# Performance work log

Hardware: AMD Instinct MI355X
Metric: run time of the kernel (lower is better)

The kernel has to match this reference:

```python
"""Hybrid decoder block: parallel gated token mixers (short gated convolution + RWKV-7 time mixing)
merged by per-channel sigmoid gates, product-key expert retrieval (PEER) channel mixer,
Gemma-3n-style per-layer input embeddings, pre-RMSNorm, final RMSNorm.

Inputs:  x (BATCH, SEQ, D_MODEL) float32, p (DEPTH, BATCH, SEQ, PLE_DIM) float32, plus
         per-layer parameters stacked along a leading DEPTH axis.
Output:  (BATCH, SEQ, D_MODEL).
All mixing is causal: position t reads positions <= t only.
"""
import jax, jax.numpy as jnp
from jax import lax

D_MODEL = 1024
BATCH = 8
SEQ = 8192
DEPTH = 1

CONV_DIM = 512
CONV_K = 3
RWKV_HEADS = 8
RWKV_HEAD_DIM = 64
RWKV_DIM = RWKV_HEADS * RWKV_HEAD_DIM
DECAY_RANK = 64
ICLR_RANK = 64
GATE_RANK = 128
DECAY_SCALE = 0.6065306597126334
GN_EPS = 64e-5
CONV_PROJ = 3 * CONV_DIM
RWKV_PROJ = 3 * RWKV_DIM + DECAY_RANK + ICLR_RANK + GATE_RANK
GATE_PROJ = 2 * D_MODEL
IN_PROJ = CONV_PROJ + RWKV_PROJ + GATE_PROJ
PEER_HEADS = 8
PEER_NKEYS = 128
PEER_EXPERTS = PEER_NKEYS * PEER_NKEYS
PEER_QDIM = 256
PEER_HALF = PEER_QDIM // 2
PEER_TOPK = 16
PEER_TOKEN_BLOCK = 128
PLE_DIM = 256
NORM_EPS = 1e-6


def rmsnorm(x, g):
    xf = x.astype(jnp.float32)
    y = xf * lax.rsqrt(jnp.mean(xf * xf, axis=-1, keepdims=True) + NORM_EPS)
    return y.astype(x.dtype) * g


def short_conv_mixer(z, conv_w, conv_b):
    gate_b, gate_c, x_in = jnp.split(z, 3, axis=-1)
    u = gate_c * x_in
    y = lax.conv_general_dilated(u, conv_w[:, None, :], window_strides=(1,), padding=[(CONV_K - 1, 0)],
                                 dimension_numbers=('NWC', 'WIO', 'NWC'), feature_group_count=CONV_DIM)
    return gate_b * (y + conv_b)


def rwkv7_scan(r, w, k, v, kk, a):
    bsz, _, nh, nd = r.shape
    xs = tuple(jnp.moveaxis(t, 1, 0) for t in (r, w, k, v, kk, a))

    def step(S, inp):
        r_t, w_t, k_t, v_t, kk_t, a_t = inp
        s_kk = jnp.einsum('bhvk,bhk->bhv', S, kk_t)
        S = (S * w_t[:, :, None, :] - s_kk[..., None] * (kk_t * a_t)[:, :, None, :]
             + v_t[..., None] * k_t[:, :, None, :])
        return S, jnp.einsum('bhvk,bhk->bhv', S, r_t)

    s0 = jnp.zeros((bsz, nh, nd, nd), jnp.float32)
    _, ys = lax.scan(step, s0, xs)
    return jnp.moveaxis(ys, 0, 1)


def rwkv7_mixer(z, shift_mu, w0, w_up, a0, a_up, g_up, k_k, k_a, r_k, ln_g, ln_b):
    bsz, seq, _ = z.shape
    f32 = jnp.float32
    z_prev = jnp.pad(z, ((0, 0), (1, 0), (0, 0)))[:, :-1]
    z = z + shift_mu * (z_prev - z)
    r, k, v, wd, ad, gd = jnp.split(
        z, [RWKV_DIM, 2 * RWKV_DIM, 3 * RWKV_DIM, 3 * RWKV_DIM + DECAY_RANK,
            3 * RWKV_DIM + DECAY_RANK + ICLR_RANK], axis=-1)
    d = (w0 + jnp.tanh(wd) @ w_up).astype(f32)
    decay = jnp.exp(-DECAY_SCALE * jax.nn.sigmoid(d))
    a = jax.nn.sigmoid(a0 + ad @ a_up)
    g = jax.nn.sigmoid(gd) @ g_up
    heads = lambda t: t.reshape(bsz, seq, RWKV_HEADS, RWKV_HEAD_DIM).astype(f32)
    kk = heads(k * k_k)
    kk = kk * lax.rsqrt(jnp.sum(kk * kk, axis=-1, keepdims=True) + 1e-12)
    k = k * (1.0 + (a - 1.0) * k_a)
    rh, kh, vh, ah, wh = heads(r), heads(k), heads(v), heads(a), heads(decay)
    y = rwkv7_scan(rh, wh, kh, vh, kk, ah)
    mu = jnp.mean(y, axis=-1, keepdims=True)
    var = jnp.mean(jnp.square(y - mu), axis=-1, keepdims=True)
    y = ((y - mu) * lax.rsqrt(var + GN_EPS)).reshape(bsz, seq, RWKV_DIM) * ln_g + ln_b
    bonus = jnp.sum(rh * kh * r_k.astype(f32), axis=-1, keepdims=True) * vh
    y = (y + bonus.reshape(bsz, seq, RWKV_DIM)) * g
    return y.astype(z.dtype)


def peer_ffn(u, wq, subkeys, tab_u, tab_v):
    bsz, seq, dm = u.shape
    blocks = u.reshape(-1, PEER_TOKEN_BLOCK, dm)

    def one_block(xb):
        tb = xb.shape[0]
        q = (xb @ wq).reshape(tb, PEER_HEADS, 2, PEER_HALF)
        s = jnp.einsum('thcd,hcnd->thcn', q, subkeys)
        sv, si = lax.top_k(s, PEER_TOPK)
        cand_s = (sv[:, :, 0, :, None] + sv[:, :, 1, None, :]).reshape(tb, PEER_HEADS, PEER_TOPK * PEER_TOPK)
        cand_i = (si[:, :, 0, :, None] * PEER_NKEYS + si[:, :, 1, None, :]).reshape(tb, PEER_HEADS, PEER_TOPK * PEER_TOPK)
        top_s, pos = lax.top_k(cand_s, PEER_TOPK)
        idx = jnp.take_along_axis(cand_i, pos, axis=-1)
        gate = jax.nn.softmax(top_s.astype(jnp.float32), axis=-1).astype(xb.dtype)
        hid = jax.nn.gelu(jnp.einsum('td,thkd->thk', xb, tab_u[idx]))
        return jnp.einsum('thk,thkd->td', gate * hid, tab_v[idx])

    return lax.map(one_block, blocks).reshape(bsz, seq, dm)


def setup_inputs(seed: int = 0) -> dict:
    key = jax.random.key(seed)
    ks = iter(jax.random.split(key, 40))
    nrm = lambda shape, scale: jax.random.normal(next(ks), shape, jnp.float32) * scale
    L = DEPTH
    return {
        'x': nrm((BATCH, SEQ, D_MODEL), 1.0),
        'p': nrm((DEPTH, BATCH, SEQ, PLE_DIM), 1.0),
        'norm_mix_g': 1.0 + nrm((L, D_MODEL), 0.02),
        'w_in': nrm((L, D_MODEL, IN_PROJ), D_MODEL ** -0.5),
        'conv_w': nrm((L, CONV_K, CONV_DIM), CONV_K ** -0.5),
        'conv_b': nrm((L, CONV_DIM), 0.01),
        'shift_mu': jax.random.uniform(next(ks), (L, RWKV_PROJ), jnp.float32),
        'w0': nrm((L, RWKV_DIM), 0.5),
        'w_up': nrm((L, DECAY_RANK, RWKV_DIM), 0.5 * DECAY_RANK ** -0.5),
        'a0': nrm((L, RWKV_DIM), 0.5),
        'a_up': nrm((L, ICLR_RANK, RWKV_DIM), 0.5 * ICLR_RANK ** -0.5),
        'g_up': nrm((L, GATE_RANK, RWKV_DIM), GATE_RANK ** -0.5),
        'k_k': 0.85 + nrm((L, RWKV_DIM), 0.05),
        'k_a': 1.0 + nrm((L, RWKV_DIM), 0.05),
        'r_k': nrm((L, RWKV_HEADS, RWKV_HEAD_DIM), 0.1),
        'ln_x_g': 1.0 + nrm((L, RWKV_DIM), 0.02),
        'ln_x_b': nrm((L, RWKV_DIM), 0.01),
        'w_branch_a': nrm((L, CONV_DIM, D_MODEL), CONV_DIM ** -0.5),
        'w_branch_b': nrm((L, RWKV_DIM, D_MODEL), RWKV_DIM ** -0.5),
        'w_out': nrm((L, D_MODEL, D_MODEL), D_MODEL ** -0.5),
        'norm_ffn_g': 1.0 + nrm((L, D_MODEL), 0.02),
        'peer_wq': nrm((L, D_MODEL, PEER_HEADS * PEER_QDIM), D_MODEL ** -0.5),
        'peer_subkeys': nrm((L, PEER_HEADS, 2, PEER_NKEYS, PEER_HALF), PEER_HALF ** -0.5),
        'peer_u': nrm((L, PEER_EXPERTS, D_MODEL), D_MODEL ** -0.5),
        'peer_v': nrm((L, PEER_EXPERTS, D_MODEL), (PEER_HEADS * PEER_TOPK) ** -0.5),
        'norm_ple_g': 1.0 + nrm((L, D_MODEL), 0.02),
        'ple_gate_w': nrm((L, D_MODEL, D_MODEL), D_MODEL ** -0.5),
        'ple_proj_w': nrm((L, PLE_DIM, D_MODEL), PLE_DIM ** -0.5),
        'final_norm_g': 1.0 + nrm((D_MODEL,), 0.02),
    }


def reference(x, p, norm_mix_g, w_in, conv_w, conv_b, shift_mu, w0, w_up, a0, a_up, g_up,
              k_k, k_a, r_k, ln_x_g, ln_x_b, w_branch_a, w_branch_b, w_out, norm_ffn_g,
              peer_wq, peer_subkeys, peer_u, peer_v, norm_ple_g, ple_gate_w, ple_proj_w,
              final_norm_g):
    h = x
    for i in range(DEPTH):
        xn = rmsnorm(h, norm_mix_g[i])
        z = xn @ w_in[i]
        z_conv = z[..., :CONV_PROJ]
        z_rwkv = z[..., CONV_PROJ:CONV_PROJ + RWKV_PROJ]
        gate_a, gate_b = jnp.split(z[..., CONV_PROJ + RWKV_PROJ:], 2, axis=-1)
        y_a = short_conv_mixer(z_conv, conv_w[i], conv_b[i]) @ w_branch_a[i]
        y_b = rwkv7_mixer(z_rwkv, shift_mu[i], w0[i], w_up[i], a0[i], a_up[i], g_up[i],
                          k_k[i], k_a[i], r_k[i], ln_x_g[i], ln_x_b[i]) @ w_branch_b[i]
        merged = jax.nn.sigmoid(gate_a) * y_a + jax.nn.sigmoid(gate_b) * y_b
        h = h + merged @ w_out[i]
        h = h + peer_ffn(rmsnorm(h, norm_ffn_g[i]), peer_wq[i], peer_subkeys[i], peer_u[i], peer_v[i])
        ple_gate = jax.nn.sigmoid(rmsnorm(h, norm_ple_g[i]) @ ple_gate_w[i])
        h = h + ple_gate * (p[i] @ ple_proj_w[i])
    return rmsnorm(h, final_norm_g)
```

## Files before the change

### kernel.hip

```cpp
#include <hip/hip_runtime.h>
#include <hip/hip_cooperative_groups.h>
#include <cstdio>
namespace cg = cooperative_groups;

#ifndef REP_MASK
#define REP_MASK 0u
#endif
#ifndef ONE_LAUNCH
#define ONE_LAUNCH 1
#endif

#define LAS __attribute__((address_space(3)))
typedef _Float16 h16;
typedef _Float16 h16x8 __attribute__((ext_vector_type(8)));
typedef _Float16 h16x4 __attribute__((ext_vector_type(4)));
typedef _Float16 h16x2 __attribute__((ext_vector_type(2)));
typedef float f32x4 __attribute__((ext_vector_type(4)));
typedef float f32x2 __attribute__((ext_vector_type(2)));
typedef unsigned u32x4 __attribute__((ext_vector_type(4)));
typedef unsigned u32x2 __attribute__((ext_vector_type(2)));

constexpr int MTOK = 65536, DM = 1024, SEQ = 8192, NB = 8;
constexpr int NIN = 5376;
constexpr int NTHREADS = 512, NWAVES = 8, NBLK = 256;
// ... 37 lines not shown
constexpr size_t O_BD = O_ZC + 64 * MiB;
constexpr size_t O_GG = O_ZC + 128 * MiB;
constexpr size_t O_MERGED = O_ZC;
constexpr size_t O_H2B = O_ZC;
constexpr size_t O_PQ = O_ZR;
constexpr size_t O_SST = O_ZR + 64 * MiB;
constexpr size_t O_Y = O_ZR + 96 * MiB;
constexpr size_t O_YB = O_ZR + 160 * MiB;
constexpr size_t O_IDX = O_ZR;
constexpr size_t O_GATE = O_ZR + 16 * MiB;
constexpr size_t O_PP = O_ZR + 64 * MiB;
constexpr size_t O_SCORES = O_ZG;

struct Args {
    const float* in[29];
    float* out;
    unsigned char* ws;
    int ph_lo, ph_hi;
};

__device__ __forceinline__ int tid_() { int t = threadIdx.x; asm volatile("" : "+v"(t)); return t; }
__device__ __forceinline__ float sigmoidf_(float x) { return __builtin_amdgcn_rcpf(1.0f + __expf(-x)); }
template <int CTRL> __device__ __forceinline__ float dpp_(float v) { return __builtin_bit_cast(float, __builtin_amdgcn_update_dpp(0, __builtin_bit_cast(int, v), CTRL, 0xF, 0xF, true)); }
__device__ __forceinline__ float x32_(float v, int lane) { const auto r = __builtin_amdgcn_permlane32_swap(__builtin_bit_cast(unsigned, v), __builtin_bit_cast(unsigned, v), false, false); return __builtin_bit_cast(float, (lane & 32) ? r[0] : r[1]); }
__device__ __forceinline__ float x16_(float v, int lane) { const auto r = __builtin_amdgcn_permlane16_swap(__builtin_bit_cast(unsigned, v), __builtin_bit_cast(unsigned, v), false, false); return __builtin_bit_cast(float, (lane & 16) ? r[0] : r[1]); }
__device__ __forceinline__ float x8_(float v) { return dpp_<0x128>(v); }
__device__ __forceinline__ float xhm_(float v) { return dpp_<0x141>(v); }
__device__ __forceinline__ float wave_sum(float v) {
    const int lane = threadIdx.x & 63;
    v += dpp_<0xB1>(v); v += dpp_<0x4E>(v); v += dpp_<0x141>(v); v += dpp_<0x140>(v);
    v += x16_(v, lane); v += x32_(v, lane);
    return v;
}
__device__ __forceinline__ h16x8 pack8(f32x4 a, f32x4 b) {
    h16x8 r;
    r[0] = (h16)a[0]; r[1] = (h16)a[1]; r[2] = (h16)a[2]; r[3] = (h16)a[3];
    r[4] = (h16)b[0]; r[5] = (h16)b[1]; r[6] = (h16)b[2]; r[7] = (h16)b[3];
    return r;
}
__device__ __forceinline__ h16x4 pack4(f32x4 a) {
    h16x4 r; r[0] = (h16)a[0]; r[1] = (h16)a[1]; r[2] = (h16)a[2]; r[3] = (h16)a[3]; return r;
}

#define XB_TMO      128
#define XB_XCNT(j)  (256  + 64 * (j))
#define XB_XSUB(j)  (1280 + 64 * (j))
#define XB_XGEN(j)  (2304 + 64 * (j))
#define XB_TOP      3328
#define XB_TOPGEN   3392
#define XCD_BAR_WORDS 3456
#define XB_SPIN_CAP (1u << 18)

__device__ __forceinline__ unsigned xb_ld(unsigned* p)              { return __hip_atomic_load(p, __ATOMIC_RELAXED, __HIP_MEMORY_SCOPE_AGENT); }
__device__ __forceinline__ unsigned xb_add(unsigned* p, unsigned v) { return __hip_atomic_fetch_add(p, v, __ATOMIC_RELAXED, __HIP_MEMORY_SCOPE_AGENT); }
__device__ __forceinline__ unsigned xb_xcc_id() { return (unsigned)__builtin_amdgcn_s_getreg((3 << 11) | 20) & 0xFu; }
#define XB_SPIN(cond, bar) do { unsigned _sp = 0; while (cond) { __builtin_amdgcn_s_sleep(1); \
    if ((++_sp & 255u) == 0u) { if (xb_ld(&(bar)[XB_TMO])) break; if (_sp > XB_SPIN_CAP) { atomicAdd(&(bar)[XB_TMO], 1u); break; } } } } while (0)

struct XcdBarrier {
    unsigned* bar; unsigned x;
    volatile LAS unsigned* st;
};

__device__ __forceinline__ XcdBarrier xcd_barrier_post(unsigned* bar, volatile LAS unsigned* st) {
    XcdBarrier b; b.bar = bar; b.x = xb_xcc_id(); b.st = st;
    if (threadIdx.x == 0) (void)xb_add(&bar[XB_XCNT(b.x)], 1u);
// ... 151 lines not shown
#undef PG8_SCHED
}
}
using pg8::Unit;
typedef const f32x4 (&AccRef)[2][2][4][2];

#define EPI_LOOP_BEGIN \
    _Pragma("unroll") for (int ai = 0; ai < 2; ++ai) _Pragma("unroll") for (int m = 0; m < 4; ++m) { \
        const int row = u.pm * 256 + ai * 128 + wr * 64 + m * 16 + fr; \
        _Pragma("unroll") for (int bj = 0; bj < 2; ++bj) { \
            const int col = u.pn * 256 + bj * 128 + wc * 32 + 8 * fq; \
            const f32x4 v0 = acc[ai][bj][m][0], v1 = acc[ai][bj][m][1];
#define EPI_LOOP_END } }

struct EpiZ {
    h16 *zc, *zr, *zg;
    __device__ __forceinline__ void operator()(AccRef acc, const Unit& u, int wr, int wc, int fr, int fq) const {
        const int colt = u.pn * 256; h16* base; int ld, c0;
        if (colt < 1536) { base = zc; ld = 1536; c0 = colt; } else if (colt < 3328) { base = zr; ld = 1792; c0 = colt - 1536; } else { base = zg; ld = 2048; c0 = colt - 3328; }
        EPI_LOOP_BEGIN
            *(h16x8*)(base + (size_t)row * ld + (col - colt + c0)) = pack8(v0, v1);
        EPI_LOOP_END
    }
};
struct EpiF16 {
    h16* O; int ld;
    __device__ __forceinline__ void operator()(AccRef acc, const Unit& u, int wr, int wc, int fr, int fq) const {
        EPI_LOOP_BEGIN
            *(h16x8*)(O + (size_t)row * ld + col) = pack8(v0, v1);
        EPI_LOOP_END
    }
};
struct EpiYA {
    const h16* zg; float* tmp;
    __device__ __forceinline__ void operator()(AccRef acc, const Unit& u, int wr, int wc, int fr, int fq) const {
        EPI_LOOP_BEGIN
            const h16x8 gv = *(const h16x8*)(zg + (size_t)row * 2048 + col);
            f32x4 o0, o1;
#pragma unroll
            for (int j = 0; j < 4; ++j) { o0[j] = sigmoidf_((float)gv[j]) * v0[j]; o1[j] = sigmoidf_((float)gv[4 + j]) * v1[j]; }
            float* p = tmp + (size_t)row * 1024 + col;
            *(f32x4*)p = o0; *(f32x4*)(p + 4) = o1;
        EPI_LOOP_END
    }
};
struct EpiYB {
    const h16* zg; const float* tmp; h16* merged;
    __device__ __forceinline__ void operator()(AccRef acc, const Unit& u, int wr, int wc, int fr, int fq) const {
        EPI_LOOP_BEGIN
            const h16x8 gv = *(const h16x8*)(zg + (size_t)row * 2048 + 1024 + col);
            const float* p = tmp + (size_t)row * 1024 + col;
            f32x4 o0 = *(const f32x4*)p, o1 = *(const f32x4*)(p + 4);
#pragma unroll
            for (int j = 0; j < 4; ++j) { o0[j] += sigmoidf_((float)gv[j]) * v0[j]; o1[j] += sigmoidf_((float)gv[4 + j]) * v1[j]; }
            *(h16x8*)(merged + (size_t)row * 1024 + col) = pack8(o0, o1);
        EPI_LOOP_END
    }
};
struct EpiH1 {
    const float* x; float* out; h16* hb; float* part;
    __device__ __forceinline__ void operator()(AccRef acc, const Unit& u, int wr, int wc, int fr, int fq) const {
#pragma unroll
        for (int ai = 0; ai < 2; ++ai)
#pragma unroll
            for (int m = 0; m < 4; ++m) {
                const int row = u.pm * 256 + ai * 128 + wr * 64 + m * 16 + fr; float ss = 0.f;
#pragma unroll
                for (int bj = 0; bj < 2; ++bj) {
                    const int col = u.pn * 256 + bj * 128 + wc * 32 + 8 * fq;
                    const float* xp = x + (size_t)row * 1024 + col;
                    f32x4 o0 = *(const f32x4*)xp + acc[ai][bj][m][0], o1 = *(const f32x4*)(xp + 4) + acc[ai][bj][m][1];
                    float* op = out + (size_t)row * 1024 + col;
                    *(f32x4*)op = o0; *(f32x4*)(op + 4) = o1;
                    *(h16x8*)(hb + (size_t)row * 1024 + col) = pack8(o0, o1);
                    ss += (o0[0] * o0[0] + o0[1] * o0[1]) + (o0[2] * o0[2] + o0[3] * o0[3]) + (o1[0] * o1[0] + o1[1] * o1[1]) + (o1[2] * o1[2] + o1[3] * o1[3]);
                }
                ss += __shfl_xor(ss, 16); ss += __shfl_xor(ss, 32);
                if (fq == 0) part[(size_t)row * 16 + u.pn * 4 + wc] = ss;
            }
    }
};
struct EpiGate {
    float* out; const h16* pp; const float* rs2; float* part;
    __device__ __forceinline__ void operator()(AccRef acc, const Unit& u, int wr, int wc, int fr, int fq) const {
#pragma unroll
        for (int ai = 0; ai < 2; ++ai)
#pragma unroll
// ... 440 lines not shown
#pragma unroll
            for (int s2 = 0; s2 < t; ++s2) v -= T[s2] * GT[t * 36 + 16 + s2];
            T[t] = v; }
#pragma unroll
        for (int t = 0; t < 16; ++t) TM[r16 * 20 + t] = T[t];
        asm volatile("s_waitcnt lgkmcnt(0)" ::: "memory");
        float bcol[16];
#pragma unroll
        for (int s2 = 0; s2 < 16; ++s2) bcol[s2] = (s2 <= r16) ? GT[(16 + r16) * 36 + 16 + s2] : 0.f;
        h16x8 tb0, tb1, tp0, tp1;
#pragma unroll
        for (int r = 0; r < 16; ++r) { float s0 = 0.f, s1 = 0.f;
#pragma unroll
            for (int s2 = r; s2 < 16; ++s2) { const float tv = TM[r * 20 + s2]; s0 += tv * btil[s2]; s1 += tv * bcol[s2]; }
            s0 *= post;
            if (r < 8) { tb0[r] = (h16)s0; tp0[r] = (h16)s1; } else { tb1[r - 8] = (h16)s0; tp1[r - 8] = (h16)s1; } }
        { h16* bp = BD + e0 + ut_ov(lane, 0); *(h16x8*)bp = tb0; *(h16x8*)(bp + 8) = tb1; }
        if (lane < 16) {
            h16x8 a0, a1, p0, p1;
#pragma unroll
            for (int s2 = 0; s2 < 16; ++s2) { const float av = (s2 < ln) ? GT[ln * 36 + s2] : 0.f, pv = (s2 <= ln) ? GT[(16 + ln) * 36 + s2] : 0.f;
                if (s2 < 8) { a0[s2] = (h16)av; p0[s2] = (h16)pv; } else { a1[s2 - 8] = (h16)av; p1[s2 - 8] = (h16)pv; } }
            h16* ap = WD + e0 + (size_t)(lane >> 2) * 512 + (lane & 3) * 16;
            *(h16x8*)ap = a0; *(h16x8*)(ap + 8) = a1;
            *(h16x8*)(ap + 4 * 512) = p0; *(h16x8*)(ap + 4 * 512 + 8) = p1;
            *(h16x8*)(ap + 8 * 512) = tp0; *(h16x8*)(ap + 8 * 512 + 8) = tp1;
        }
        (WD + e0 + (size_t)12 * 512)[lane] = (h16)w16;
        asm volatile("s_waitcnt lgkmcnt(0)" ::: "memory");
    }
}
struct UtOps { u32x2 ka[2][2], rt[2][2], kt[4], tb[4], at, apt, tp, vb, w16[4]; };
struct UtRes { __amdgpu_buffer_rsrc_t kk, r, ks, bd, wd, vt, y; };
__device__ __forceinline__ __amdgpu_buffer_rsrc_t mkrsrc(const void* p) { return __builtin_amdgcn_make_buffer_rsrc((void*)p, 0, 0x7fffffff, 0x00020000); }
__device__ __forceinline__ void ut_load(UtOps& o, const UtRes& R, int so, unsigned offK, unsigned offT, unsigned offV, unsigned offF) {
#pragma unroll
    for (int ks = 0; ks < 2; ++ks)
#pragma unroll
        for (int p = 0; p < 2; ++p) { o.ka[ks][p] = __builtin_amdgcn_raw_buffer_load_b64(R.kk, offK + 64u * ks + 32u * p, so, 0); o.rt[ks][p] = __builtin_amdgcn_raw_buffer_load_b64(R.r, offK + 64u * ks + 32u * p, so, 0); }
#pragma unroll
    for (int kt = 0; kt < 4; ++kt) { o.kt[kt] = __builtin_amdgcn_raw_buffer_load_b64(R.ks, offT + 4096u * kt, so, 0); o.tb[kt] = __builtin_amdgcn_raw_buffer_load_b64(R.bd, offT + 4096u * kt, so, 0); }
    o.at = __builtin_amdgcn_raw_buffer_load_b64(R.wd, offT, so, 0); o.apt = __builtin_amdgcn_raw_buffer_load_b64(R.wd, offT + 4096u, so, 0); o.tp = __builtin_amdgcn_raw_buffer_load_b64(R.wd, offT + 8192u, so, 0);
    o.vb = __builtin_amdgcn_raw_buffer_load_b64(R.vt, offV, so, 0);
#pragma unroll
    for (int kt = 0; kt < 4; ++kt) o.w16[kt] = __builtin_amdgcn_raw_buffer_load_b64(R.wd, offF + 12u * 1024u + 32u * kt, so, 0);
}
__device__ __forceinline__ f32x4 h4f(u32x2 v) { const h16x4 h = __builtin_bit_cast(h16x4, v); return (f32x4){(float)h[0], (float)h[1], (float)h[2], (float)h[3]}; }
__device__ __forceinline__ h16x8 cat8(u32x2 lo, u32x2 hi) { u32x4 r; r[0] = lo[0]; r[1] = lo[1]; r[2] = hi[0]; r[3] = hi[1]; return __builtin_bit_cast(h16x8, r); }
__device__ __forceinline__ void ut_block(const UtOps& o, f32x4 (&S)[4], const UtRes& R, unsigned offY, int so) {
    const f32x4 zf = (f32x4){0.f, 0.f, 0.f, 0.f}; const u32x2 zu = (u32x2){0u, 0u};
    const h16x8 sb0 = pack8(S[0], S[1]), sb1 = pack8(S[2], S[3]);
    const h16x8 vb = cat8(o.vb, zu);
    f32x4 x1 = zf, y = zf;
    x1 = __builtin_amdgcn_mfma_f32_16x16x32_f16(cat8(o.ka[0][0], o.ka[0][1]), sb0, x1, 0, 0, 0); y = __builtin_amdgcn_mfma_f32_16x16x32_f16(cat8(o.rt[0][0], o.rt[0][1]), sb0, y, 0, 0, 0);
    x1 = __builtin_amdgcn_mfma_f32_16x16x32_f16(cat8(o.ka[1][0], o.ka[1][1]), sb1, x1, 0, 0, 0); y = __builtin_amdgcn_mfma_f32_16x16x32_f16(cat8(o.rt[1][0], o.rt[1][1]), sb1, y, 0, 0, 0);
    x1 = __builtin_amdgcn_mfma_f32_16x16x32_f16(cat8(o.at, zu), vb, x1, 0, 0, 0); y = __builtin_amdgcn_mfma_f32_16x16x32_f16(cat8(o.apt, zu), vb, y, 0, 0, 0);
    f32x4 St[4];
#pragma unroll
    for (int kt = 0; kt < 4; ++kt) St[kt] = __builtin_amdgcn_mfma_f32_16x16x32_f16(cat8(o.kt[kt], zu), vb, S[kt] * h4f(o.w16[kt]), 0, 0, 0);
    const h16x8 xb = pack8(-x1, zf);
    y = __builtin_amdgcn_mfma_f32_16x16x32_f16(cat8(o.tp, zu), xb, y, 0, 0, 0);
#pragma unroll
    for (int kt = 0; kt < 4; ++kt) S[kt] = __builtin_amdgcn_mfma_f32_16x16x32_f16(cat8(o.tb[kt], zu), xb, St[kt], 0, 0, 0);
#pragma unroll
    for (int rg = 0; rg < 4; ++rg) { const h16 hv = (h16)y[rg]; __builtin_amdgcn_raw_buffer_store_b16(__builtin_bit_cast(unsigned short, hv), R.y, offY + 1024u * rg, so, 0); }
}
__device__ __forceinline__ void phase_ut_seq(const Args& a, LAS unsigned char* lds) {
// ... 152 lines not shown
#pragma unroll
        for (int j = 0; j < 16; ++j) L[j] = 0u;
#pragma unroll
        for (int i = 0; i < 16; ++i)
#pragma unroll
            for (int j = 0; j < 16; ++j) if ((i + 1) * (j + 1) <= 16) ins16(L, (ord32(sv[0][i] + sv[1][j]) & ~255u) | (unsigned)(255 - (i * 16 + j)));
        float e[16]; float den = 0.f; const float mx = unord32(L[0] & ~255u) * rs;
        unsigned short id[16];
#pragma unroll
        for (int k = 0; k < 16; ++k) {
            const float v = unord32(L[k] & ~255u) * rs; e[k] = __expf(v - mx); den += e[k];
            const unsigned pos = 255u - (L[k] & 255u); const unsigned i = pos >> 4, j = pos & 15u;
            id[k] = (unsigned short)((unsigned)LI[i * 512 + tid] * 128u + (unsigned)LI[(16 + j) * 512 + tid]);
        }
        const float inv = __builtin_amdgcn_rcpf(den);
        u32x4 i0, i1;
        i0[0] = id[0] | (id[1] << 16); i0[1] = id[2] | (id[3] << 16); i0[2] = id[4] | (id[5] << 16); i0[3] = id[6] | (id[7] << 16);
        i1[0] = id[8] | (id[9] << 16); i1[1] = id[10] | (id[11] << 16); i1[2] = id[12] | (id[13] << 16); i1[3] = id[14] | (id[15] << 16);
        u32x4* ip = (u32x4*)(IDX + (size_t)task * 16); ip[0] = i0; ip[1] = i1;
        f32x4* gp = (f32x4*)(GATE + (size_t)task * 16);
#pragma unroll
        for (int k4 = 0; k4 < 4; ++k4) gp[k4] = (f32x4){e[4 * k4] * inv, e[4 * k4 + 1] * inv, e[4 * k4 + 2] * inv, e[4 * k4 + 3] * inv};
    }
}

__device__ __forceinline__ float gelu_tanh(float x) { const float u = 0.7978845608028654f * (x + 0.044715f * x * x * x); return 0.5f * x * (1.0f + tanhf_(u)); }
__device__ __forceinline__ unsigned xcc_id() { return (unsigned)__builtin_amdgcn_s_getreg((3 << 11) | 20) & 7u; }
constexpr int GA_TC = 32, GA_NCH = MTOK / GA_TC;
__device__ __forceinline__ void dec16(const u32x4 q, float (&o)[16]) {
#pragma unroll
    for (int w = 0; w < 4; ++w) { const f32x2 lo = __builtin_amdgcn_cvt_pk_f32_fp8((int)q[w], false), hi = __builtin_amdgcn_cvt_pk_f32_fp8((int)q[w], true);
        o[4 * w] = lo[0]; o[4 * w + 1] = lo[1]; o[4 * w + 2] = hi[0]; o[4 * w + 3] = hi[1]; }
}
struct GIdx { u32x4 a, b; };
__device__ __forceinline__ GIdx g_ldidx(const unsigned short* IDX, int t, int r8) { const u32x4* ip = (const u32x4*)(IDX + (size_t)t * 128 + 16 * r8); GIdx r; r.a = ip[0]; r.b = ip[1]; return r; }
__device__ __forceinline__ void g_issue8(const unsigned char* TBs, unsigned lo, const u32x4 ix, u32x4 (&q)[8]) {
#pragma unroll
    for (int i = 0; i < 8; ++i) { const unsigned w = ix[i >> 1]; const unsigned e = (i & 1) ? (w >> 16) : (w & 0xffffu); q[i] = *(const u32x4*)(TBs + (e * 128u + lo)); }
}
struct GSide { u32x4 a, b, c, d; };
template <int PH> __device__ __forceinline__ GSide g_ldside(const Args& a, int t, int j, int m, int r8) {
    GSide r;
    if (PH == 0) { const u32x4* xp = (const u32x4*)((const h16*)(a.ws + O_H1B) + (size_t)t * 1024 + 128 * j + 16 * m); r.a = xp[0]; r.b = xp[1]; r.c = r.a; r.d = r.b; }
    else { const u32x4* cp = (const u32x4*)((const float*)(a.ws + O_COEF) + (size_t)t * 128 + 16 * r8); r.a = cp[0]; r.b = cp[1]; r.c = cp[2]; r.d = cp[3]; }
    return r;
}
template <int PH, int HALF> __device__ __forceinline__ void g_half(u32x4 (&q)[8], const GSide& sd, float (&pa)[16]) {
    if (PH == 0) {
        float x[16];
#pragma unroll
        for (int k = 0; k < 8; ++k) { const h16x8 xa = __builtin_bit_cast(h16x8, sd.a), xb = __builtin_bit_cast(h16x8, sd.b); x[k] = (float)xa[k]; x[8 + k] = (float)xb[k]; }
#pragma unroll
        for (int i = 0; i < 8; ++i) { float d[16]; dec16(q[i], d); float s0 = 0.f, s1 = 0.f;
#pragma unroll
            for (int k = 0; k < 8; ++k) { s0 += x[2 * k] * d[2 * k]; s1 += x[2 * k + 1] * d[2 * k + 1]; }
            pa[8 * HALF + i] = s0 + s1; }
    } else {
#pragma unroll
        for (int i = 0; i < 8; ++i) { float d[16]; dec16(q[i], d);
            const float cf = __uint_as_float(HALF == 0 ? (i < 4 ? sd.a[i & 3] : sd.b[i & 3]) : (i < 4 ? sd.c[i & 3] : sd.d[i & 3]));
#pragma unroll
            for (int k = 0; k < 16; ++k) pa[k] += cf * d[k];
            if (i + 1 < 8) asm volatile("" : "+v"(q[i + 1][0]), "+v"(q[i + 1][1]), "+v"(q[i + 1][2]), "+v"(q[i + 1][3]));
        }
    }
}
template <int PH> __device__ __forceinline__ void g_finish(const Args& a, int t, int j, int lane, float (&p)[16]) {
    const int m = lane & 7, r8 = lane >> 3;
    float q8[8], q4[4], q2[2];
    if (PH == 0) {
#pragma unroll
        for (int i = 0; i < 8; ++i) { const float keep = (lane & 4) ? p[i + 8] : p[i], send = (lane & 4) ? p[i] : p[i + 8]; q8[i] = keep + xhm_(send); }
#pragma unroll
        for (int i = 0; i < 4; ++i) { const float keep = (lane & 2) ? q8[i + 4] : q8[i], send = (lane & 2) ? q8[i] : q8[i + 4]; q4[i] = keep + dpp_<0x4E>(send); }
#pragma unroll
        for (int i = 0; i < 2; ++i) { const float keep = (lane & 1) ? q4[i + 2] : q4[i], send = (lane & 1) ? q4[i] : q4[i + 2]; q2[i] = keep + dpp_<0xB1>(send); }
        *(f32x2*)((float*)(a.ws + O_PART) + ((size_t)j * MTOK + t) * 128 + 16 * r8 + 2 * m) = (f32x2){q2[0], q2[1]};
    } else {
#pragma unroll
        for (int i = 0; i < 8; ++i) { const float keep = (lane & 32) ? p[i + 8] : p[i], send = (lane & 32) ? p[i] : p[i + 8]; q8[i] = keep + x32_(send, lane); }
#pragma unroll
        for (int i = 0; i < 4; ++i) { const float keep = (lane & 16) ? q8[i + 4] : q8[i], send = (lane & 16) ? q8[i] : q8[i + 4]; q4[i] = keep + x16_(send, lane); }
#pragma unroll
        for (int i = 0; i < 2; ++i) { const float keep = (lane & 8) ? q4[i + 2] : q4[i], send = (lane & 8) ? q4[i] : q4[i + 2]; q2[i] = keep + x8_(send); }
        const int col = 128 * j + 16 * m + 2 * r8;
        float* op = a.out + (size_t)t * 1024 + col;
        f32x2 hv = *(const f32x2*)op; hv[0] += q2[0]; hv[1] += q2[1];
        *(f32x2*)op = hv;
        *(h16x2*)((h16*)(a.ws + O_H2B) + (size_t)t * 1024 + col) = (h16x2){(h16)hv[0], (h16)hv[1]};
        const float ss = wave_sum(hv[0] * hv[0] + hv[1] * hv[1]);
        if (lane == 0) ((float*)(a.ws + O_SS2))[(size_t)t * 8 + j] = ss;
    }
}
template <int PH>
__device__ __forceinline__ void phase_gather(const Args& a, int cset) {
    const int tid = tid_(), lane = tid & 63, m = lane & 7, r8 = lane >> 3;
    unsigned* ctr = (unsigned*)(a.ws + O_CTR) + cset * 8 * 64;
    const unsigned short* IDX = (const unsigned short*)(a.ws + O_IDX);
    const unsigned j0 = xcc_id();
    for (unsigned dj = 0; dj < 8; ++dj) {
        const unsigned j = (j0 + dj) & 7u;
        const unsigned char* TB = a.ws + (PH ? O_V8 : O_U8) + (size_t)j * 16384 * 128; const unsigned lo16 = 16u * (unsigned)m;
        for (;;) {
            unsigned c = 0; if (lane == 0) c = __hip_atomic_fetch_add(ctr + j * 64, 1u, __ATOMIC_RELAXED, __HIP_MEMORY_SCOPE_AGENT);
            c = (unsigned)__builtin_amdgcn_readfirstlane((int)c);
            if (c >= (unsigned)GA_NCH) break;
            const int t0 = c * GA_TC;
            u32x4 qa[8], qb[8]; GSide sd, sn; GIdx ix, ixn;
            ix = g_ldidx(IDX, t0, r8); g_issue8(TB, lo16, ix.a, qa); sd = g_ldside<PH>(a, t0, j, m, r8);
#pragma unroll 1
            for (int ti = 0; ti < GA_TC; ++ti) {
                const int t = t0 + ti, tn = (ti + 1 < GA_TC) ? t + 1 : t;
                g_issue8(TB, lo16, ix.b, qb); ixn = g_ldidx(IDX, tn, r8); sn = g_ldside<PH>(a, tn, j, m, r8);
                float p[16];
                if (PH == 1) {
#pragma unroll
                    for (int k = 0; k < 16; ++k) p[k] = 0.f;
                }
                g_half<PH, 0>(qa, sd, p);
                g_issue8(TB, lo16, ixn.a, qa);
                g_half<PH, 1>(qb, sd, p);
                g_finish<PH>(a, t, j, lane, p);
                ix = ixn; sd = sn;
            }
        }
    }
}
__device__ __forceinline__ void phase_coef(const Args& a) {
    const int tid = tid_();
    const float* PART = (const float*)(a.ws + O_PART); const unsigned short* IDX = (const unsigned short*)(a.ws + O_IDX);
    const float* GATE = (const float*)(a.ws + O_GATE); const float* RS1 = (const float*)(a.ws + O_RS1);
    const float* USC = (const float*)(a.ws + O_USC); const float* VSC = (const float*)(a.ws + O_VSC); float* COEF = (float*)(a.ws + O_COEF);
    for (int i = blockIdx.x * NTHREADS + tid; i < MTOK * 128; i += gridDim.x * NTHREADS) {
        float s = 0.f;
#pragma unroll
        for (int j = 0; j < 8; ++j) s += PART[(size_t)j * MTOK * 128 + i];
        const unsigned e = IDX[i];
        COEF[i] = GATE[i] * gelu_tanh(RS1[i >> 7] * USC[e] * s) * VSC[e];
    }
}

__device__ __forceinline__ void phase_final(const Args& a) {
    const int tid = tid_(), lane = tid & 63, wave = tid >> 6;
    const int gw = blockIdx.x * NWAVES + wave, NGW = gridDim.x * NWAVES;
    const float* part = (const float*)(a.ws + O_PART3); const float* fg = a.in[28];
    f32x4 g4[4];
#pragma unroll
    for (int j = 0; j < 4; ++j) g4[j] = *((const f32x4*)fg + lane + 64 * j);
    for (int r = gw; r < MTOK; r += NGW) {
        float s = (lane < 16) ? part[(size_t)r * 16 + lane] : 0.f;
        s = wave_sum(s);
        const float rs = rsqrtf(s * (1.f / 1024.f) + NORM_EPS);
        f32x4* xr = (f32x4*)(a.out + (size_t)r * 1024) + lane;
#pragma unroll
        for (int j = 0; j < 4; ++j) xr[64 * j] = xr[64 * j] * rs * g4[j];
// ... 2 lines not shown

constexpr int NPHASE = 19;
__global__ void __launch_bounds__(NTHREADS, 2) mk(Args a) {
    extern __shared__ __attribute__((aligned(16))) unsigned char smem[];
    LAS unsigned char* lds = (LAS unsigned char*)smem;
    unsigned char* ws = a.ws;
#if ONE_LAUNCH
    cg::grid_group grid = cg::this_grid();
    volatile LAS unsigned* bst = (volatile LAS unsigned*)(lds + 131072);
    if (threadIdx.x < 2) bst[threadIdx.x] = 0u;
    __syncthreads();
    const XcdBarrier xbar = xcd_barrier_post((unsigned*)(a.ws + O_BAR), bst);
    bool first_sync = true;
#define SYNC() do { if (first_sync) { grid.sync(); first_sync = false; } else xcd_barrier(xbar); } while (0)
#else
#define SYNC() do {} while (0)
#endif
#define IN(k) (a.ph_lo <= (k) && (k) < a.ph_hi)
#define SEAM(k) do { if (IN(k) && IN((k) + 1)) SYNC(); } while (0)
#define REPS(k) ((((REP_MASK) >> (k)) & 1u) ? 2 : 1)
    const int G = gridDim.x, bid = blockIdx.x;
    if (IN(0)) for (int rep = 0; rep < REPS(0); ++rep) { if (rep) SYNC(); phase_prep(a, lds); } SEAM(0);
    if (IN(1)) for (int rep = 0; rep < REPS(1); ++rep) { if (rep) SYNC(); pg8::Gemm g{(const h16*)(ws + O_XN), (const h16*)(ws + O_WIN), MTOK, NIN, 1024}; pg8::StaticOrder S; S.init(MTOK, NIN, G, bid);
        EpiZ E{(h16*)(ws + O_ZC), (h16*)(ws + O_ZR), (h16*)(ws + O_ZG)}; pg8::gemm_phase(lds, g, S, E); } SEAM(1);
    if (IN(2)) for (int rep = 0; rep < REPS(2); ++rep) { if (rep) SYNC(); phase_conv(a); phase_rwkv_prep(a); } SEAM(2);
    if (IN(3)) for (int rep = 0; rep < REPS(3); ++rep) { if (rep) SYNC(); pg8::Gemm g{(const h16*)(ws + O_APR), (const h16*)(ws + O_WLR), MTOK, 1536, 256}; pg8::StaticOrder S; S.init(MTOK, 1536, G, bid);
        h16* R = (h16*)a.out; h16* KS = R + (size_t)MTOK * 512; h16* KK = KS + (size_t)2 * MTOK * 512;
        EpiLR E{a.in[7], a.in[9], a.in[13], (h16*)(ws + O_WD), KS, (h16*)(ws + O_BD), (h16*)(ws + O_GG), KK}; pg8::gemm_phase(lds, g, S, E); } SEAM(3);
    if (IN(4)) for (int rep = 0; rep < REPS(4); ++rep) { if (rep) SYNC(); phase_ut_pre(a, lds); }
    SEAM(5);
    if (IN(6)) for (int rep = 0; rep < REPS(6); ++rep) { if (rep) SYNC(); phase_ut_seq(a, lds); } SEAM(6);
    if (IN(7)) for (int rep = 0; rep < REPS(7); ++rep) { if (rep) SYNC(); phase_rwkv_post(a); } SEAM(7);
    if (IN(8)) for (int rep = 0; rep < REPS(8); ++rep) { if (rep) SYNC(); pg8::Gemm g{(const h16*)(ws + O_CA), (const h16*)(ws + O_WA), MTOK, 1024, 512}; pg8::StaticOrder S; S.init(MTOK, 1024, G, bid);
        EpiYA E{(const h16*)(ws + O_ZG), a.out}; pg8::gemm_phase(lds, g, S, E); } SEAM(8);
    if (IN(9)) for (int rep = 0; rep < REPS(9); ++rep) { if (rep) SYNC(); pg8::Gemm g{(const h16*)(ws + O_YB), (const h16*)(ws + O_WB), MTOK, 1024, 512}; pg8::StaticOrder S; S.init(MTOK, 1024, G, bid);
        EpiYB E{(const h16*)(ws + O_ZG), a.out, (h16*)(ws + O_MERGED)}; pg8::gemm_phase(lds, g, S, E); } SEAM(9);
    if (IN(10)) for (int rep = 0; rep < REPS(10); ++rep) { if (rep) SYNC(); pg8::Gemm g{(const h16*)(ws + O_MERGED), (const h16*)(ws + O_WO), MTOK, 1024, 1024}; pg8::StaticOrder S; S.init(MTOK, 1024, G, bid);
        EpiH1 E{a.in[0], a.out, (h16*)(ws + O_H1B), (float*)(ws + O_PART1)}; pg8::gemm_phase(lds, g, S, E); } SEAM(10);
    if (IN(11)) for (int rep = 0; rep < REPS(11); ++rep) { if (rep) SYNC(); pg8::Gemm g{(const h16*)(ws + O_H1B), (const h16*)(ws + O_WS), MTOK, 2048, 1024}; pg8::StaticOrder S; S.init(MTOK, 2048, G, bid);
        EpiF16 E{(h16*)(ws + O_SCORES), 2048}; pg8::gemm_phase(lds, g, S, E); } SEAM(11);
    if (IN(12)) for (int rep = 0; rep < REPS(12); ++rep) { if (rep) SYNC(); phase_topk(a, lds); } SEAM(12);
    if (IN(13)) for (int rep = 0; rep < REPS(13); ++rep) { if (rep) SYNC(); phase_gather<0>(a, 2 * rep); } SEAM(13);
    if (IN(14)) for (int rep = 0; rep < REPS(14); ++rep) { if (rep) SYNC(); phase_coef(a); } SEAM(14);
    if (IN(15)) for (int rep = 0; rep < REPS(15); ++rep) { if (rep) SYNC(); phase_gather<1>(a, 1); } SEAM(15);
    if (IN(16)) for (int rep = 0; rep < REPS(16); ++rep) { if (rep) SYNC(); pg8::Gemm g{(const h16*)(ws + O_P16), (const h16*)(ws + O_WP), MTOK, 1024, 256}; pg8::StaticOrder S; S.init(MTOK, 1024, G, bid);
        EpiF16 E{(h16*)(ws + O_PP), 1024}; pg8::gemm_phase(lds, g, S, E); } SEAM(16);
    if (IN(17)) for (int rep = 0; rep < REPS(17); ++rep) { if (rep) SYNC(); pg8::Gemm g{(const h16*)(ws + O_H2B), (const h16*)(ws + O_WG), MTOK, 1024, 1024}; pg8::StaticOrder S; S.init(MTOK, 1024, G, bid);
        EpiGate E{a.out, (const h16*)(ws + O_PP), (const float*)(ws + O_SS2), (float*)(ws + O_PART3)}; pg8::gemm_phase(lds, g, S, E); } SEAM(17);
    if (IN(18)) for (int rep = 0; rep < REPS(18); ++rep) { if (rep) SYNC(); phase_final(a); }
}

extern "C" void kernel_launch(void* const* d_in, const int* in_sizes, int n_in, void* d_out, int out_size, void* d_ws, size_t ws_size, hipStream_t stream) {
    static int ready = 0;
    if (!ready) {
        if (n_in != 29 || ws_size < WS_END) { fprintf(stderr, "kernel_launch: unexpected n_in %d / ws %zu (need %zu)\n", n_in, ws_size, (size_t)WS_END); ready = -1; return; }
        if (hipFuncSetAttribute((const void*)mk, hipFuncAttributeMaxDynamicSharedMemorySize, LDS_BYTES) != hipSuccess) { fprintf(stderr, "hipFuncSetAttribute failed\n"); ready = -1; return; }
        ready = 1;
    }
    if (ready < 0) return;
    Args a{};
    for (int i = 0; i < 29; ++i) a.in[i] = (const float*)d_in[i];
    a.out = (float*)d_out; a.ws = (unsigned char*)d_ws;
#if ONE_LAUNCH
    (void)hipMemsetAsync((unsigned char*)d_ws + O_BAR, 0, 16384, stream);
    a.ph_lo = 0; a.ph_hi = NPHASE;
    void* args[] = {&a};
    hipLaunchCooperativeKernel((const void*)mk, dim3(NBLK), dim3(NTHREADS), args, LDS_BYTES, stream);
#else
    const int phases[] = {0, 1, 2, 3, 4, 5, 6, 7, 8, 9, 10, 11, 12, 13, 14, 15, 16, 17, 18};
// ... 4 lines not shown
```

Baseline: 4.881 ms.

## Store gated branch intermediate in fp16 and vectorize PEER gather with buffer loads

The y_a intermediate passed between the two branch GEMM epilogues is now written and read as fp16 instead of fp32, halving that round-trip traffic at some precision cost. The PEER gather phases switch index, side-input and partial-sum accesses to raw buffer loads and stores, and rewrite the fp8 dot and accumulate loops using packed f32x2 FMAs. Scheduling barriers are added in phase 0 to keep loads and compute interleaved. The goal is to cut memory traffic and ALU instruction count in the epilogues and the gather loops.

Result: faster. 4.725 ms (-3.2%).

```diff
diff --git a/kernel.hip b/kernel.hip
--- a/kernel.hip
+++ b/kernel.hip
@@ -93,6 +93,7 @@
     v += x16_(v, lane); v += x32_(v, lane);
     return v;
 }
+__device__ __forceinline__ __amdgpu_buffer_rsrc_t mkrsrc(const void* p) { return __builtin_amdgcn_make_buffer_rsrc((void*)p, 0, 0x7fffffff, 0x00020000); }
 __device__ __forceinline__ h16x8 pack8(f32x4 a, f32x4 b) {
     h16x8 r;
     r[0] = (h16)a[0]; r[1] = (h16)a[1]; r[2] = (h16)a[2]; r[3] = (h16)a[3];
@@ -310,27 +311,26 @@
     }
 };
 struct EpiYA {
-    const h16* zg; float* tmp;
+    const h16* zg; h16* tmp;
     __device__ __forceinline__ void operator()(AccRef acc, const Unit& u, int wr, int wc, int fr, int fq) const {
         EPI_LOOP_BEGIN
             const h16x8 gv = *(const h16x8*)(zg + (size_t)row * 2048 + col);
             f32x4 o0, o1;
 #pragma unroll
             for (int j = 0; j < 4; ++j) { o0[j] = sigmoidf_((float)gv[j]) * v0[j]; o1[j] = sigmoidf_((float)gv[4 + j]) * v1[j]; }
-            float* p = tmp + (size_t)row * 1024 + col;
-            *(f32x4*)p = o0; *(f32x4*)(p + 4) = o1;
+            *(h16x8*)(tmp + (size_t)row * 1024 + col) = pack8(o0, o1);
         EPI_LOOP_END
     }
 };
 struct EpiYB {
-    const h16* zg; const float* tmp; h16* merged;
+    const h16* zg; const h16* tmp; h16* merged;
     __device__ __forceinline__ void operator()(AccRef acc, const Unit& u, int wr, int wc, int fr, int fq) const {
         EPI_LOOP_BEGIN
             const h16x8 gv = *(const h16x8*)(zg + (size_t)row * 2048 + 1024 + col);
-            const float* p = tmp + (size_t)row * 1024 + col;
-            f32x4 o0 = *(const f32x4*)p, o1 = *(const f32x4*)(p + 4);
-#pragma unroll
-            for (int j = 0; j < 4; ++j) { o0[j] += sigmoidf_((float)gv[j]) * v0[j]; o1[j] += sigmoidf_((float)gv[4 + j]) * v1[j]; }
+            const h16x8 tv = *(const h16x8*)(tmp + (size_t)row * 1024 + col);
+            f32x4 o0, o1;
+#pragma unroll
+            for (int j = 0; j < 4; ++j) { o0[j] = (float)tv[j] + sigmoidf_((float)gv[j]) * v0[j]; o1[j] = (float)tv[4 + j] + sigmoidf_((float)gv[4 + j]) * v1[j]; }
             *(h16x8*)(merged + (size_t)row * 1024 + col) = pack8(o0, o1);
         EPI_LOOP_END
     }
@@ -837,7 +837,6 @@
 }
 struct UtOps { u32x2 ka[2][2], rt[2][2], kt[4], tb[4], at, apt, tp, vb, w16[4]; };
 struct UtRes { __amdgpu_buffer_rsrc_t kk, r, ks, bd, wd, vt, y; };
-__device__ __forceinline__ __amdgpu_buffer_rsrc_t mkrsrc(const void* p) { return __builtin_amdgcn_make_buffer_rsrc((void*)p, 0, 0x7fffffff, 0x00020000); }
 __device__ __forceinline__ void ut_load(UtOps& o, const UtRes& R, int so, unsigned offK, unsigned offT, unsigned offV, unsigned offF) {
 #pragma unroll
     for (int ks = 0; ks < 2; ++ks)
@@ -1056,40 +1055,51 @@
     for (int w = 0; w < 4; ++w) { const f32x2 lo = __builtin_amdgcn_cvt_pk_f32_fp8((int)q[w], false), hi = __builtin_amdgcn_cvt_pk_f32_fp8((int)q[w], true);
         o[4 * w] = lo[0]; o[4 * w + 1] = lo[1]; o[4 * w + 2] = hi[0]; o[4 * w + 3] = hi[1]; }
 }
+__device__ __forceinline__ void dec16p(const u32x4 q, f32x2 (&o)[8]) {
+#pragma unroll
+    for (int w = 0; w < 4; ++w) { o[2 * w] = __builtin_amdgcn_cvt_pk_f32_fp8((int)q[w], false); o[2 * w + 1] = __builtin_amdgcn_cvt_pk_f32_fp8((int)q[w], true); }
+}
 struct GIdx { u32x4 a, b; };
-__device__ __forceinline__ GIdx g_ldidx(const unsigned short* IDX, int t, int r8) { const u32x4* ip = (const u32x4*)(IDX + (size_t)t * 128 + 16 * r8); GIdx r; r.a = ip[0]; r.b = ip[1]; return r; }
+__device__ __forceinline__ GIdx g_ldidx(__amdgpu_buffer_rsrc_t IDX, int t, int r8) { GIdx r; r.a = __builtin_amdgcn_raw_buffer_load_b128(IDX, 32 * r8, t * 256, 0); r.b = __builtin_amdgcn_raw_buffer_load_b128(IDX, 32 * r8 + 16, t * 256, 0); return r; }
 __device__ __forceinline__ void g_issue8(const unsigned char* TBs, unsigned lo, const u32x4 ix, u32x4 (&q)[8]) {
 #pragma unroll
     for (int i = 0; i < 8; ++i) { const unsigned w = ix[i >> 1]; const unsigned e = (i & 1) ? (w >> 16) : (w & 0xffffu); q[i] = *(const u32x4*)(TBs + (e * 128u + lo)); }
 }
 struct GSide { u32x4 a, b, c, d; };
-template <int PH> __device__ __forceinline__ GSide g_ldside(const Args& a, int t, int j, int m, int r8) {
+template <int PH> __device__ __forceinline__ GSide g_ldside(__amdgpu_buffer_rsrc_t SD, int t, int j, int m, int r8) {
     GSide r;
-    if (PH == 0) { const u32x4* xp = (const u32x4*)((const h16*)(a.ws + O_H1B) + (size_t)t * 1024 + 128 * j + 16 * m); r.a = xp[0]; r.b = xp[1]; r.c = r.a; r.d = r.b; }
-    else { const u32x4* cp = (const u32x4*)((const float*)(a.ws + O_COEF) + (size_t)t * 128 + 16 * r8); r.a = cp[0]; r.b = cp[1]; r.c = cp[2]; r.d = cp[3]; }
+    if (PH == 0) { r.a = __builtin_amdgcn_raw_buffer_load_b128(SD, 32 * m, t * 2048 + 256 * j, 0); r.b = __builtin_amdgcn_raw_buffer_load_b128(SD, 32 * m + 16, t * 2048 + 256 * j, 0); r.c = r.a; r.d = r.b; }
+    else { r.a = __builtin_amdgcn_raw_buffer_load_b128(SD, 64 * r8, t * 512, 0); r.b = __builtin_amdgcn_raw_buffer_load_b128(SD, 64 * r8 + 16, t * 512, 0); r.c = __builtin_amdgcn_raw_buffer_load_b128(SD, 64 * r8 + 32, t * 512, 0); r.d = __builtin_amdgcn_raw_buffer_load_b128(SD, 64 * r8 + 48, t * 512, 0); }
     return r;
 }
 template <int PH, int HALF> __device__ __forceinline__ void g_half(u32x4 (&q)[8], const GSide& sd, float (&pa)[16]) {
     if (PH == 0) {
-        float x[16];
-#pragma unroll
-        for (int k = 0; k < 8; ++k) { const h16x8 xa = __builtin_bit_cast(h16x8, sd.a), xb = __builtin_bit_cast(h16x8, sd.b); x[k] = (float)xa[k]; x[8 + k] = (float)xb[k]; }
-#pragma unroll
-        for (int i = 0; i < 8; ++i) { float d[16]; dec16(q[i], d); float s0 = 0.f, s1 = 0.f;
-#pragma unroll
-            for (int k = 0; k < 8; ++k) { s0 += x[2 * k] * d[2 * k]; s1 += x[2 * k + 1] * d[2 * k + 1]; }
-            pa[8 * HALF + i] = s0 + s1; }
+        f32x2 x2[8];
+        { const h16x8 xa = __builtin_bit_cast(h16x8, sd.a), xb = __builtin_bit_cast(h16x8, sd.b);
+#pragma unroll
+          for (int k = 0; k < 4; ++k) { x2[k] = (f32x2){(float)xa[2 * k], (float)xa[2 * k + 1]}; x2[4 + k] = (f32x2){(float)xb[2 * k], (float)xb[2 * k + 1]}; } }
+#pragma unroll
+        for (int i = 0; i < 8; ++i) { f32x2 d2[8]; dec16p(q[i], d2); f32x2 s2 = x2[0] * d2[0];
+#pragma unroll
+            for (int k = 1; k < 8; ++k) s2 = __builtin_elementwise_fma(x2[k], d2[k], s2);
+            pa[8 * HALF + i] = s2[0] + s2[1];
+            if (i + 1 < 8) asm volatile("" : "+v"(q[i + 1][0]), "+v"(q[i + 1][1]), "+v"(q[i + 1][2]), "+v"(q[i + 1][3])); }
     } else {
-#pragma unroll
-        for (int i = 0; i < 8; ++i) { float d[16]; dec16(q[i], d);
-            const float cf = __uint_as_float(HALF == 0 ? (i < 4 ? sd.a[i & 3] : sd.b[i & 3]) : (i < 4 ? sd.c[i & 3] : sd.d[i & 3]));
-#pragma unroll
-            for (int k = 0; k < 16; ++k) pa[k] += cf * d[k];
+        f32x2 a2[8];
+#pragma unroll
+        for (int k = 0; k < 8; ++k) a2[k] = (f32x2){pa[2 * k], pa[2 * k + 1]};
+#pragma unroll
+        for (int i = 0; i < 8; ++i) { f32x2 d2[8]; dec16p(q[i], d2);
+            const float cf = __uint_as_float(HALF == 0 ? (i < 4 ? sd.a[i & 3] : sd.b[i & 3]) : (i < 4 ? sd.c[i & 3] : sd.d[i & 3])); const f32x2 c2 = (f32x2){cf, cf};
+#pragma unroll
+            for (int k = 0; k < 8; ++k) a2[k] = __builtin_elementwise_fma(c2, d2[k], a2[k]);
             if (i + 1 < 8) asm volatile("" : "+v"(q[i + 1][0]), "+v"(q[i + 1][1]), "+v"(q[i + 1][2]), "+v"(q[i + 1][3]));
         }
-    }
-}
-template <int PH> __device__ __forceinline__ void g_finish(const Args& a, int t, int j, int lane, float (&p)[16]) {
+#pragma unroll
+        for (int k = 0; k < 8; ++k) { pa[2 * k] = a2[k][0]; pa[2 * k + 1] = a2[k][1]; }
+    }
+}
+template <int PH> __device__ __forceinline__ void g_finish(const Args& a, __amdgpu_buffer_rsrc_t PRT, int t, int j, int lane, float (&p)[16]) {
     const int m = lane & 7, r8 = lane >> 3;
     float q8[8], q4[4], q2[2];
     if (PH == 0) {
@@ -1099,7 +1109,7 @@
         for (int i = 0; i < 4; ++i) { const float keep = (lane & 2) ? q8[i + 4] : q8[i], send = (lane & 2) ? q8[i] : q8[i + 4]; q4[i] = keep + dpp_<0x4E>(send); }
 #pragma unroll
         for (int i = 0; i < 2; ++i) { const float keep = (lane & 1) ? q4[i + 2] : q4[i], send = (lane & 1) ? q4[i] : q4[i + 2]; q2[i] = keep + dpp_<0xB1>(send); }
-        *(f32x2*)((float*)(a.ws + O_PART) + ((size_t)j * MTOK + t) * 128 + 16 * r8 + 2 * m) = (f32x2){q2[0], q2[1]};
+        __builtin_amdgcn_raw_buffer_store_b64((u32x2){__float_as_uint(q2[0]), __float_as_uint(q2[1])}, PRT, (16 * r8 + 2 * m) * 4, (j * MTOK + t) * 512, 0);
     } else {
 #pragma unroll
         for (int i = 0; i < 8; ++i) { const float keep = (lane & 32) ? p[i + 8] : p[i], send = (lane & 32) ? p[i] : p[i + 8]; q8[i] = keep + x32_(send, lane); }
@@ -1120,7 +1130,7 @@
 __device__ __forceinline__ void phase_gather(const Args& a, int cset) {
     const int tid = tid_(), lane = tid & 63, m = lane & 7, r8 = lane >> 3;
     unsigned* ctr = (unsigned*)(a.ws + O_CTR) + cset * 8 * 64;
-    const unsigned short* IDX = (const unsigned short*)(a.ws + O_IDX);
+    const __amdgpu_buffer_rsrc_t IDX = mkrsrc(a.ws + O_IDX), SDR = mkrsrc(a.ws + (PH ? O_COEF : O_H1B)), PRT = mkrsrc(a.ws + O_PART);
     const unsigned j0 = xcc_id();
     for (unsigned dj = 0; dj < 8; ++dj) {
         const unsigned j = (j0 + dj) & 7u;
@@ -1131,20 +1141,23 @@
             if (c >= (unsigned)GA_NCH) break;
             const int t0 = c * GA_TC;
             u32x4 qa[8], qb[8]; GSide sd, sn; GIdx ix, ixn;
-            ix = g_ldidx(IDX, t0, r8); g_issue8(TB, lo16, ix.a, qa); sd = g_ldside<PH>(a, t0, j, m, r8);
+            ix = g_ldidx(IDX, t0, r8); g_issue8(TB, lo16, ix.a, qa); sd = g_ldside<PH>(SDR, t0, j, m, r8);
 #pragma unroll 1
             for (int ti = 0; ti < GA_TC; ++ti) {
                 const int t = t0 + ti, tn = (ti + 1 < GA_TC) ? t + 1 : t;
-                g_issue8(TB, lo16, ix.b, qb); ixn = g_ldidx(IDX, tn, r8); sn = g_ldside<PH>(a, tn, j, m, r8);
+                g_issue8(TB, lo16, ix.b, qb); ixn = g_ldidx(IDX, tn, r8); sn = g_ldside<PH>(SDR, tn, j, m, r8);
                 float p[16];
                 if (PH == 1) {
 #pragma unroll
                     for (int k = 0; k < 16; ++k) p[k] = 0.f;
                 }
+                if (PH == 0) __builtin_amdgcn_sched_barrier(0);
                 g_half<PH, 0>(qa, sd, p);
+                if (PH == 0) __builtin_amdgcn_sched_barrier(0);
                 g_issue8(TB, lo16, ixn.a, qa);
+                if (PH == 0) __builtin_amdgcn_sched_barrier(0);
                 g_half<PH, 1>(qb, sd, p);
-                g_finish<PH>(a, t, j, lane, p);
+                g_finish<PH>(a, PRT, t, j, lane, p);
                 ix = ixn; sd = sn;
             }
         }
@@ -1213,9 +1226,9 @@
     if (IN(6)) for (int rep = 0; rep < REPS(6); ++rep) { if (rep) SYNC(); phase_ut_seq(a, lds); } SEAM(6);
     if (IN(7)) for (int rep = 0; rep < REPS(7); ++rep) { if (rep) SYNC(); phase_rwkv_post(a); } SEAM(7);
     if (IN(8)) for (int rep = 0; rep < REPS(8); ++rep) { if (rep) SYNC(); pg8::Gemm g{(const h16*)(ws + O_CA), (const h16*)(ws + O_WA), MTOK, 1024, 512}; pg8::StaticOrder S; S.init(MTOK, 1024, G, bid);
-        EpiYA E{(const h16*)(ws + O_ZG), a.out}; pg8::gemm_phase(lds, g, S, E); } SEAM(8);
+        EpiYA E{(const h16*)(ws + O_ZG), (h16*)a.out}; pg8::gemm_phase(lds, g, S, E); } SEAM(8);
     if (IN(9)) for (int rep = 0; rep < REPS(9); ++rep) { if (rep) SYNC(); pg8::Gemm g{(const h16*)(ws + O_YB), (const h16*)(ws + O_WB), MTOK, 1024, 512}; pg8::StaticOrder S; S.init(MTOK, 1024, G, bid);
-        EpiYB E{(const h16*)(ws + O_ZG), a.out, (h16*)(ws + O_MERGED)}; pg8::gemm_phase(lds, g, S, E); } SEAM(9);
+        EpiYB E{(const h16*)(ws + O_ZG), (const h16*)a.out, (h16*)(ws + O_MERGED)}; pg8::gemm_phase(lds, g, S, E); } SEAM(9);
     if (IN(10)) for (int rep = 0; rep < REPS(10); ++rep) { if (rep) SYNC(); pg8::Gemm g{(const h16*)(ws + O_MERGED), (const h16*)(ws + O_WO), MTOK, 1024, 1024}; pg8::StaticOrder S; S.init(MTOK, 1024, G, bid);
         EpiH1 E{a.in[0], a.out, (h16*)(ws + O_H1B), (float*)(ws + O_PART1)}; pg8::gemm_phase(lds, g, S, E); } SEAM(10);
     if (IN(11)) for (int rep = 0; rep < REPS(11); ++rep) { if (rep) SYNC(); pg8::Gemm g{(const h16*)(ws + O_H1B), (const h16*)(ws + O_WS), MTOK, 2048, 1024}; pg8::StaticOrder S; S.init(MTOK, 2048, G, bid);
```
